# Kernel optimization log

Measured on AMD Instinct MI355X. Metric: run time of the kernel, lower is better.

Reference implementation:

```python
"""One inference step of a 2-layer hybrid decoder trunk with Hymba-style parallel head groups.

Each layer: sandwich RMSNorm around (i) a token-mixing sub-layer whose single combined input
projection feeds four parallel mixers (multi-scale causal pooling | Conformer convolution module |
chunked causal spatial-gating MLP | short gated convolution), concatenated into one output
projection, and (ii) a dense squared-ReLU MLP. Prompt and sample requests share all weights.

Inputs:
  x_prompt    (BATCH, SEQ, D_MODEL)          positions 0..SEQ-1 (new sequences)
  x_sample    (DEC_BATCH, DEC_SEQ, D_MODEL)  positions PAST_LEN..PAST_LEN+DEC_SEQ-1
  state_pool  (DEPTH, DEC_BATCH, POOL_BUF, GROUP_WIDTH)       last 15 pooling-mixer input rows
  state_conv  (DEPTH, DEC_BATCH, CONV_WIDTH-1, GROUP_WIDTH)   last 30 GLU outputs (depthwise conv input)
  state_short (DEPTH, DEC_BATCH, SHORT_WIDTH-1, GROUP_WIDTH)  last 2 gated rows C*h (short conv input)
  weights with a leading DEPTH axis.
Returns the tuple
  (y_prompt (BATCH, SEQ, D_MODEL),
   y_sample (DEC_BATCH, DEC_SEQ, D_MODEL),
   new_pool_prompt  (DEPTH, BATCH, 15, 256),      new_pool_sample  (DEPTH, DEC_BATCH, 15, 256),
   new_conv_prompt  (DEPTH, BATCH, 30, 256),      new_conv_sample  (DEPTH, DEC_BATCH, 30, 256),
   new_short_prompt (DEPTH, BATCH, 2, 256),       new_short_sample (DEPTH, DEC_BATCH, 2, 256),
   chunk_v_sample   (DEPTH, DEC_BATCH, DEC_SEQ, 256))  normalised v rows opening the new 128-chunk
"""
import jax, jax.numpy as jnp
from jax import lax

D_MODEL = 1024
BATCH = 8
SEQ = 2048
DEPTH = 2
DEC_BATCH = 128
DEC_SEQ = 4
PAST_LEN = 16384

MIX_WIDTH = D_MODEL
N_MIXERS = 4
GROUP_WIDTH = MIX_WIDTH // N_MIXERS
N_SUB = 4
SUB_DIM = GROUP_WIDTH // N_SUB
POOL_WINDOWS = (2, 4, 8, 16)
POOL_BUF = max(POOL_WINDOWS) - 1
CONV_WIDTH = 31
SHORT_WIDTH = 3
CHUNK = 128
D_FF = 4 * D_MODEL
EPS = 1e-6
IN_WIDTH = GROUP_WIDTH * (1 + 2 + 2 + 3)


def rms_norm(x, g):
    xf = x.astype(jnp.float32)
    y = xf * lax.rsqrt(jnp.mean(xf * xf, axis=-1, keepdims=True) + EPS)
    return (y * g.astype(jnp.float32)).astype(x.dtype)


def layer_norm(x, g, b):
    xf = x.astype(jnp.float32)
    mu = jnp.mean(xf, axis=-1, keepdims=True)
    xc = xf - mu
    var = jnp.mean(xc * xc, axis=-1, keepdims=True)
    y = xc * lax.rsqrt(var + EPS) * g.astype(jnp.float32) + b.astype(jnp.float32)
    return y.astype(x.dtype)


def causal_depthwise_conv(x, buf, w):
    """x (B,T,C), buf (B,K-1,C) previous inputs, w (K,C); y[t] = sum_k w[k] * in[t-K+1+k]."""
    ext = jnp.concatenate([buf.astype(x.dtype), x], axis=1)
    k = w.shape[0]
    y = lax.conv_general_dilated(ext, w.astype(ext.dtype)[:, None, :], window_strides=(1,),
                                 padding="VALID", dimension_numbers=("NWC", "WIO", "NWC"),
                                 feature_group_count=x.shape[-1])
    return y, ext[:, ext.shape[1] - (k - 1):]


def pool_mixer(a, buf, pos0, w_pool, scale):
    """Multi-scale trailing mean pooling minus identity, per-group linear map, per-channel scale.
    a (B,T,256), buf (B,15,256), w_pool (4,64,64), scale (256,)."""
    bn, t, _ = a.shape
    p = POOL_BUF
    ext = jnp.concatenate([buf.astype(jnp.float32), a.astype(jnp.float32)], axis=1)
    cs = jnp.concatenate([jnp.zeros((bn, 1, GROUP_WIDTH), jnp.float32),
                          jnp.cumsum(ext, axis=1)], axis=1)
    pos = pos0 + jnp.arange(t)
    cur = ext[:, p:]
    outs = []
    for gi, w in enumerate(POOL_WINDOWS):
        sl = slice(gi * SUB_DIM, (gi + 1) * SUB_DIM)
        win_sum = cs[:, p + 1:p + 1 + t, sl] - cs[:, p + 1 - w:p + 1 - w + t, sl]
        cnt = jnp.minimum(w, pos + 1).astype(jnp.float32)[None, :, None]
        outs.append(win_sum / cnt - cur[..., sl])
    d = jnp.stack(outs, axis=2)
    y = jnp.einsum("btgc,gcd->btgd", d, w_pool.astype(jnp.float32)).reshape(bn, t, GROUP_WIDTH)
    y = y * scale.astype(jnp.float32)
    return y.astype(a.dtype), ext[:, ext.shape[1] - p:].astype(a.dtype)


def conformer_conv(z, buf, conv_w, conv_b, ln_g, ln_b):
    """GLU -> causal depthwise conv (31) -> per-head LayerNorm -> swish. z (B,T,512)."""
    p, gate = jnp.split(z, 2, axis=-1)
    g = p * jax.nn.sigmoid(gate)
    c, new_buf = causal_depthwise_conv(g, buf, conv_w)
    c = c + conv_b
    bn, t, _ = c.shape
    c = layer_norm(c.reshape(bn, t, N_SUB, SUB_DIM), ln_g.reshape(N_SUB, SUB_DIM),
                   ln_b.reshape(N_SUB, SUB_DIM))
    return jax.nn.silu(c).reshape(bn, t, GROUP_WIDTH), new_buf


def chunk_spatial_gating(z, ln_g, ln_b, w_s, b_s):
    """u * (W_s v + b) within 128-aligned chunks, W_s lower-triangular per head. z (B,T,512).
    The first local row is a chunk start (positions 0 and PAST_LEN are multiples of CHUNK)."""
    bn, t, _ = z.shape
    u, v = jnp.split(z, 2, axis=-1)
    v = layer_norm(v.reshape(bn, t, N_SUB, SUB_DIM), ln_g.reshape(N_SUB, SUB_DIM),
                   ln_b.reshape(N_SUB, SUB_DIM))
    n_chunks = -(-t // CHUNK)
    pad = n_chunks * CHUNK - t
    vp = jnp.pad(v, ((0, 0), (0, pad), (0, 0), (0, 0))).reshape(bn, n_chunks, CHUNK, N_SUB, SUB_DIM)
    mask = jnp.tril(jnp.ones((CHUNK, CHUNK), dtype=bool))
    w_causal = jnp.where(mask[None], w_s, jnp.zeros((), w_s.dtype))
    s = jnp.einsum("hts,bnshd->bnthd", w_causal, vp) + jnp.transpose(b_s)[None, None, :, :, None]
    s = s.reshape(bn, n_chunks * CHUNK, N_SUB, SUB_DIM)[:, :t].reshape(bn, t, GROUP_WIDTH)
    return u * s, v.reshape(bn, t, GROUP_WIDTH)


def short_gated_conv(z, buf, w):
    """B * conv3(C * h), z (B,T,768) = [B | C | h]."""
    bg, cg, h = jnp.split(z, 3, axis=-1)
    c, new_buf = causal_depthwise_conv(cg * h, buf, w)
    return bg * c, new_buf


def decoder_layer(x, pos0, pool_buf, conv_buf, short_buf, g_mix_pre, g_mix_post, g_ffn_pre,
                  g_ffn_post, w_in, w_out, w_pool, pool_scale, conv_w, conv_b, conv_ln_g,
                  conv_ln_b, sgu_ln_g, sgu_ln_b, sgu_w, sgu_b, short_w, w_up, w_down):
    gw = GROUP_WIDTH
    h = rms_norm(x, g_mix_pre)
    z = h @ w_in
    y_a, nb_pool = pool_mixer(z[..., :gw], pool_buf, pos0, w_pool, pool_scale)
    y_b, nb_conv = conformer_conv(z[..., gw:3 * gw], conv_buf, conv_w, conv_b, conv_ln_g, conv_ln_b)
    y_c, v_rows = chunk_spatial_gating(z[..., 3 * gw:5 * gw], sgu_ln_g, sgu_ln_b, sgu_w, sgu_b)
    y_d, nb_short = short_gated_conv(z[..., 5 * gw:], short_buf, short_w)
    o = jnp.concatenate([y_a, y_b, y_c, y_d], axis=-1) @ w_out
    x = x + rms_norm(o, g_mix_post)
    f = rms_norm(x, g_ffn_pre)
    f = jnp.square(jax.nn.relu(f @ w_up)) @ w_down
    x = x + rms_norm(f, g_ffn_post)
    return x, nb_pool, nb_conv, nb_short, v_rows


def setup_inputs(seed: int = 0) -> dict:
    key = jax.random.key(seed)
    ks = jax.random.split(key, 24)

    def nrm(k, shape, scale):
        return jax.random.normal(k, shape, jnp.float32) * scale

    return {
        "x_prompt": nrm(ks[0], (BATCH, SEQ, D_MODEL), 1.0),
        "x_sample": nrm(ks[1], (DEC_BATCH, DEC_SEQ, D_MODEL), 1.0),
        "state_pool": nrm(ks[2], (DEPTH, DEC_BATCH, POOL_BUF, GROUP_WIDTH), 1.0),
        "state_conv": nrm(ks[3], (DEPTH, DEC_BATCH, CONV_WIDTH - 1, GROUP_WIDTH), 0.5),
        "state_short": nrm(ks[4], (DEPTH, DEC_BATCH, SHORT_WIDTH - 1, GROUP_WIDTH), 1.0),
        "norm_mix_pre": 1.0 + nrm(ks[5], (DEPTH, D_MODEL), 0.1),
        "norm_mix_post": 1.0 + nrm(ks[6], (DEPTH, D_MODEL), 0.1),
        "norm_ffn_pre": 1.0 + nrm(ks[7], (DEPTH, D_MODEL), 0.1),
        "norm_ffn_post": 1.0 + nrm(ks[8], (DEPTH, D_MODEL), 0.1),
        "w_in": nrm(ks[9], (DEPTH, D_MODEL, IN_WIDTH), D_MODEL ** -0.5),
        "w_out": nrm(ks[10], (DEPTH, MIX_WIDTH, D_MODEL), MIX_WIDTH ** -0.5),
        "w_pool": nrm(ks[11], (DEPTH, N_SUB, SUB_DIM, SUB_DIM), SUB_DIM ** -0.5),
        "pool_scale": 1.0 + nrm(ks[12], (DEPTH, GROUP_WIDTH), 0.1),
        "conv_w": nrm(ks[13], (DEPTH, CONV_WIDTH, GROUP_WIDTH), CONV_WIDTH ** -0.5),
        "conv_b": nrm(ks[14], (DEPTH, GROUP_WIDTH), 0.01),
        "conv_ln_g": 1.0 + nrm(ks[15], (DEPTH, GROUP_WIDTH), 0.1),
        "conv_ln_b": nrm(ks[16], (DEPTH, GROUP_WIDTH), 0.01),
        "sgu_ln_g": 1.0 + nrm(ks[17], (DEPTH, GROUP_WIDTH), 0.1),
        "sgu_ln_b": nrm(ks[18], (DEPTH, GROUP_WIDTH), 0.01),
        "sgu_w": nrm(ks[19], (DEPTH, N_SUB, CHUNK, CHUNK), CHUNK ** -0.5),
        "sgu_b": 1.0 + nrm(ks[20], (DEPTH, N_SUB, CHUNK), 0.1),
        "short_w": nrm(ks[21], (DEPTH, SHORT_WIDTH, GROUP_WIDTH), SHORT_WIDTH ** -0.5),
        "w_ffn_up": nrm(ks[22], (DEPTH, D_MODEL, D_FF), D_MODEL ** -0.5),
        "w_ffn_down": nrm(ks[23], (DEPTH, D_FF, D_MODEL), D_FF ** -0.5),
    }


def reference(x_prompt, x_sample, state_pool, state_conv, state_short, norm_mix_pre,
              norm_mix_post, norm_ffn_pre, norm_ffn_post, w_in, w_out, w_pool, pool_scale,
              conv_w, conv_b, conv_ln_g, conv_ln_b, sgu_ln_g, sgu_ln_b, sgu_w, sgu_b, short_w,
              w_ffn_up, w_ffn_down):
    bp = x_prompt.shape[0]
    yp = x_prompt
    ys = x_sample
    pool_p, pool_s, conv_p, conv_s, short_p, short_s, v_s = [], [], [], [], [], [], []
    for l in range(DEPTH):
        params = (norm_mix_pre[l], norm_mix_post[l], norm_ffn_pre[l], norm_ffn_post[l], w_in[l],
                  w_out[l], w_pool[l], pool_scale[l], conv_w[l], conv_b[l], conv_ln_g[l],
                  conv_ln_b[l], sgu_ln_g[l], sgu_ln_b[l], sgu_w[l], sgu_b[l], short_w[l],
                  w_ffn_up[l], w_ffn_down[l])
        yp, pa, pb, pd, _ = decoder_layer(
            yp, 0,
            jnp.zeros((bp, POOL_BUF, GROUP_WIDTH), yp.dtype),
            jnp.zeros((bp, CONV_WIDTH - 1, GROUP_WIDTH), yp.dtype),
            jnp.zeros((bp, SHORT_WIDTH - 1, GROUP_WIDTH), yp.dtype),
            *params)
        ys, sa, sb, sd, sv = decoder_layer(ys, PAST_LEN, state_pool[l], state_conv[l],
                                           state_short[l], *params)
        pool_p.append(pa); pool_s.append(sa)
        conv_p.append(pb); conv_s.append(sb)
        short_p.append(pd); short_s.append(sd)
        v_s.append(sv)
    return (yp, ys, jnp.stack(pool_p), jnp.stack(pool_s), jnp.stack(conv_p), jnp.stack(conv_s),
            jnp.stack(short_p), jnp.stack(short_s), jnp.stack(v_s))
```

## Files before the change

kernel.hip:

```cpp
#include <hip/hip_runtime.h>
#include <hip/hip_cooperative_groups.h>
#include <cstdio>
#include <cstdint>
namespace pg8 {
#define PG8_LAS __attribute__((address_space(3)))
typedef unsigned short bf16_t;
typedef short bf16x8 __attribute__((ext_vector_type(8)));
typedef float f32x4 __attribute__((ext_vector_type(4)));
typedef unsigned u32x4 __attribute__((ext_vector_type(4)));
constexpr int KPAD = 64;
constexpr int BM = 256, BK = 64, HALF = 128, HTB = HALF * BK * 2  , STAGE_BYTES = 8 * HTB, NXCD = 8, WGM = 1;

__host__ __device__ __forceinline__ int lds_byte(int r, int c) { const int st = (r >> 4) * 2 + (c >> 5), rr = r & 15, cc = c & 31, ob = rr * 64 + cc * 2; return st * 1024 + (ob ^ (((ob >> 9) & 1) << 5)); }
__host__ __device__ __forceinline__ void stage_rc(int b, int& R, int& C) { const int st = b / 1024, sb = b % 1024, swz = sb ^ (((sb >> 9) & 1) << 5); R = (st >> 1) * 16 + swz / 64; C = (st & 1) * 32 + (swz % 64) / 2; }
__host__ __device__ __forceinline__ int perm32(int rho) { const int n = rho >> 4, i = rho & 15; return 8 * (i >> 2) + 4 * n + (i & 3); }

struct Unit { int pm, pn; };
struct Gemm { const bf16_t* A; const bf16_t* Bt; int M, N, K, lda, ldb; };

struct StaticOrder {
    int nM, nN, nwg, G, c;
    __host__ __device__ void init(int M, int N, int G_, int c_) { nM = M / BM; nN = N / BM; nwg = nM * nN; G = G_; c = c_; }
    __host__ __device__ bool next(int i, Unit& u) const {
        const long L = (long)i * G + c; if (L >= nwg) return false;
// ... 168 lines not shown
#define APAD 0
#endif
constexpr int DP = DM + APAD;
#ifndef OPAD
#define OPAD 0
#endif
constexpr int OP = DM + OPAD;
constexpr int FP = FF + HPAD;
constexpr int MP = 16384, MS = 512, MT = MP + MS;
constexpr int SEQ = 2048, NBP = 8, NSB = 128, ST = 4, DEPTH = 2;
constexpr float EPS = 1e-6f;
constexpr size_t MiB = 1u << 20;
constexpr size_t WS_SGUW = 1 * MiB;
constexpr size_t WS_W = 2 * MiB, W_LAYER = 24 * MiB, W_IN = 0, W_OUT = 9 * MiB / 2, W_UP = 7 * MiB, W_DN = 31 * MiB / 2;
constexpr size_t WS_XN = 50 * MiB, WS_O = 84 * MiB, WS_H = 120 * MiB, WS_Z = 120 * MiB, WS_CAT = 189 * MiB, WS_RS = 254 * MiB  , WS_END = 255 * MiB;
static_assert(WS_Z + (size_t)16896 * ZP * 2 <= WS_CAT && WS_XN + (size_t)16896 * DP * 2 <= WS_O && WS_CAT + (size_t)16896 * DP * 2 <= WS_H + (size_t)16896 * FP * 2 && WS_H + (size_t)16896 * FP * 2 <= WS_END, "d_ws map");
constexpr int LDS_BYTES = 147456;
constexpr int MISC_OFF = LDS_BYTES - 256;
constexpr size_t WS_CTL = 0, CTL_ZERO_BYTES = 16 * 1024;
constexpr int WAVE_SCR = 17408;
constexpr size_t OUT_Y = 0;
constexpr size_t OUT_POOL_P = (size_t)MT * DM;
constexpr size_t OUT_POOL_S = OUT_POOL_P + (size_t)DEPTH * NBP * 15 * GW;
constexpr size_t OUT_CONV_P = OUT_POOL_S + (size_t)DEPTH * NSB * 15 * GW;
constexpr size_t OUT_CONV_S = OUT_CONV_P + (size_t)DEPTH * NBP * 30 * GW;
constexpr size_t OUT_SHORT_P = OUT_CONV_S + (size_t)DEPTH * NSB * 30 * GW;
constexpr size_t OUT_SHORT_S = OUT_SHORT_P + (size_t)DEPTH * NBP * 2 * GW;
constexpr size_t OUT_V_S = OUT_SHORT_S + (size_t)DEPTH * NSB * 2 * GW;
constexpr size_t OUT_END = OUT_V_S + (size_t)DEPTH * NSB * ST * GW;

__device__ __forceinline__ float bf2f(bf16 b) { return __uint_as_float(((unsigned)b) << 16); }
__device__ __forceinline__ unsigned f2bf(float f) { unsigned u = __float_as_uint(f); return (u + 0x7fffu + ((u >> 16) & 1u)) >> 16; }
__device__ __forceinline__ unsigned pk2(float lo, float hi) { return f2bf(lo) | (f2bf(hi) << 16); }
template <int CTRL, int ROWMASK> __device__ __forceinline__ float dpp_get(float v) { return __int_as_float(__builtin_amdgcn_update_dpp(0, __float_as_int(v), CTRL, ROWMASK, 0xF, false)); }
__device__ __forceinline__ float sum8(float v) { v += dpp_get<0xB1, 0xF>(v); v += dpp_get<0x4E, 0xF>(v); v += dpp_get<0x141, 0xF>(v); return v; }
__device__ __forceinline__ float wave_sum(float v) {
    v = sum8(v); v += dpp_get<0x140, 0xF>(v); v += dpp_get<0x142, 0xA>(v); v += dpp_get<0x143, 0xC>(v);
    return __int_as_float(__builtin_amdgcn_readlane(__float_as_int(v), 63));
}
__device__ __forceinline__ void unpack8(const v4u w, float (&f)[8]) {
    f[0] = __uint_as_float(w.x << 16); f[1] = __uint_as_float(w.x & 0xffff0000u); f[2] = __uint_as_float(w.y << 16); f[3] = __uint_as_float(w.y & 0xffff0000u);
    f[4] = __uint_as_float(w.z << 16); f[5] = __uint_as_float(w.z & 0xffff0000u); f[6] = __uint_as_float(w.w << 16); f[7] = __uint_as_float(w.w & 0xffff0000u); }
__device__ __forceinline__ v4u pack8(const float (&f)[8]) { v4u w; w.x = pg8::cvt_pk_bf16(f[0], f[1]); w.y = pg8::cvt_pk_bf16(f[2], f[3]); w.z = pg8::cvt_pk_bf16(f[4], f[5]); w.w = pg8::cvt_pk_bf16(f[6], f[7]); return w; }
__device__ __forceinline__ v4u ld16(const bf16* p) { return *(const v4u*)p; }
__device__ __forceinline__ float sigm(float x) { return __builtin_amdgcn_rcpf(1.f + __builtin_amdgcn_exp2f(-1.44269504f * x)); }
#define LDS_WAIT() asm volatile("s_waitcnt lgkmcnt(0)" ::: "memory")

__device__ __forceinline__ void transpose_item(const float* __restrict__ W, int K, int N, bf16* __restrict__ WT, const float* __restrict__ gk, LAS float* scr, int item, int lane) {
    const int nblk = N / 32, kb = item / nblk, nb = item % nblk, k0 = 64 * kb, n0 = 32 * nb;
#pragma unroll 8
    for (int i = 0; i < 32; ++i) { const int kk = 2 * i + (lane >> 5); float v = W[(size_t)(k0 + kk) * N + n0 + (lane & 31)]; if (gk) v *= gk[k0 + kk]; scr[kk * 33 + (lane & 31)] = v; }
    LDS_WAIT();
    const int c = lane & 7;
#pragma unroll
    for (int j = 0; j < 4; ++j) { const int n = (lane >> 3) + 8 * j; const LAS float* s = scr + (8 * c) * 33 + n;
        v4u o; o.x = pk2(s[0 * 33], s[1 * 33]); o.y = pk2(s[2 * 33], s[3 * 33]); o.z = pk2(s[4 * 33], s[5 * 33]); o.w = pk2(s[6 * 33], s[7 * 33]);
        *(v4u*)(WT + (size_t)(n0 + n) * K + k0 + 8 * c) = o; }
    LDS_WAIT();
}
struct TrDesc { const float* W; bf16* WT; const float* gk; int K, N, k0, n0; };
__device__ __forceinline__ void tr_load(float (&v)[32], const TrDesc& d, int lane) {
    const float* p = d.W + (size_t)(d.k0 + (lane >> 5)) * d.N + d.n0 + (lane & 31);
#pragma unroll
    for (int i = 0; i < 32; ++i) v[i] = p[(size_t)(2 * i) * d.N];
}
__device__ __forceinline__ void tr_store(const float (&v)[32], const TrDesc& d, LAS float* scr, int lane) {
#pragma unroll
    for (int i = 0; i < 32; ++i) { const int kk = 2 * i + (lane >> 5); float x = v[i]; if (d.gk) x *= d.gk[d.k0 + kk]; scr[kk * 33 + (lane & 31)] = x; }
    LDS_WAIT();
    const int c = lane & 7;
#pragma unroll
    for (int j = 0; j < 4; ++j) { const int n = (lane >> 3) + 8 * j; const LAS float* s = scr + (8 * c) * 33 + n;
        v4u o; o.x = pg8::cvt_pk_bf16(s[0 * 33], s[1 * 33]); o.y = pg8::cvt_pk_bf16(s[2 * 33], s[3 * 33]); o.z = pg8::cvt_pk_bf16(s[4 * 33], s[5 * 33]); o.w = pg8::cvt_pk_bf16(s[6 * 33], s[7 * 33]);
        *(v4u*)(d.WT + (size_t)(d.n0 + n) * (d.K + WPAD) + d.k0 + 8 * c) = o; }
    LDS_WAIT();
}
__device__ __forceinline__ void fold_item(const float* __restrict__ W, bf16* __restrict__ WT, const float* __restrict__ wp, const float* __restrict__ ps, LAS float* scr, int item4, int lane) {
    const int K = DM, N = DM; const int item = item4 >> 2, q = item4 & 3; const int nblk = N / 32, g = item / nblk, nb = item % nblk, k0 = 64 * g, n0 = 32 * nb;
    LAS float* scr2 = scr + 64 * 33;
#pragma unroll 8
    for (int i = 0; i < 32; ++i) { const int kk = 2 * i + (lane >> 5); scr[kk * 33 + (lane & 31)] = W[(size_t)(k0 + kk) * N + n0 + (lane & 31)] * ps[k0 + kk]; }
    LDS_WAIT();
    const int n = lane & 31;
#pragma unroll 1
    for (int i = 0; i < 8; ++i) { const int kl = 2 * i + (lane >> 5), kk = 16 * q + kl; const float* wr = wp + (size_t)(g * 64 + kk) * 64; float a = 0.f;
#pragma unroll 16
        for (int d = 0; d < 64; ++d) a += wr[d] * scr[d * 33 + n];
        scr2[kl * 33 + n] = a; }
    LDS_WAIT();
    { const int ch = lane >> 5; const LAS float* s = scr2 + (8 * ch) * 33 + n;
        v4u o; o.x = pk2(s[0 * 33], s[1 * 33]); o.y = pk2(s[2 * 33], s[3 * 33]); o.z = pk2(s[4 * 33], s[5 * 33]); o.w = pk2(s[6 * 33], s[7 * 33]);
        *(v4u*)(WT + (size_t)(n0 + n) * (K + WPAD) + k0 + 16 * q + 8 * ch) = o; }
    LDS_WAIT();
}
__device__ __forceinline__ void rms_row_to_bf16(const float* __restrict__ xrow, bf16* __restrict__ orow, float* __restrict__ rsp, int lane) {
    const f32x4* xr = (const f32x4*)xrow + lane;
    f32x4 v[4]; float s = 0.f;
#pragma unroll
    for (int j = 0; j < 4; ++j) { v[j] = xr[64 * j]; s += (v[j].x * v[j].x + v[j].y * v[j].y) + (v[j].z * v[j].z + v[j].w * v[j].w); }
    const float rstd = rsqrtf(wave_sum(s) * (1.f / DM) + EPS);
    if (lane == 0) *rsp = rstd;
    v2u* o8 = (v2u*)orow + lane;
#pragma unroll
    for (int j = 0; j < 4; ++j) { v2u o; o.x = pg8::cvt_pk_bf16(v[j].x, v[j].y); o.y = pg8::cvt_pk_bf16(v[j].z, v[j].w); o8[64 * j] = o; }
}
struct EwRow { v2u x[4]; v2u o[4]; };
__device__ __forceinline__ f32x4 unpack4(const v2u w) { return (f32x4){__uint_as_float(w.x << 16), __uint_as_float(w.x & 0xffff0000u), __uint_as_float(w.y << 16), __uint_as_float(w.y & 0xffff0000u)}; }
__device__ __forceinline__ void ew_load(EwRow& r, const bf16* __restrict__ xrow16, const bf16* __restrict__ orow, int lane) {
    const v2u* xr = (const v2u*)xrow16 + lane; const v2u* orr = (const v2u*)orow + lane;
#pragma unroll
    for (int j = 0; j < 4; ++j) { r.x[j] = xr[64 * j]; r.o[j] = orr[64 * j]; }
}
__device__ __forceinline__ void ew_finish(const EwRow& r, const f32x4 (&gg)[4], float* __restrict__ Xrow32, bf16* __restrict__ Xrow16, bool dst16, float* __restrict__ rsp, bool write_xn, int lane) {
    f32x4 o[4], x[4]; float so = 0.f;
#pragma unroll
    for (int j = 0; j < 4; ++j) { o[j] = unpack4(r.o[j]); so += (o[j].x * o[j].x + o[j].y * o[j].y) + (o[j].z * o[j].z + o[j].w * o[j].w); }
    const float rs = rsqrtf(wave_sum(so) * (1.f / DM) + EPS); float s1 = 0.f;
#pragma unroll
    for (int j = 0; j < 4; ++j) { x[j] = unpack4(r.x[j]) + o[j] * rs * gg[j]; s1 += (x[j].x * x[j].x + x[j].y * x[j].y) + (x[j].z * x[j].z + x[j].w * x[j].w); }
    if (dst16) { v2u* Xr = (v2u*)Xrow16 + lane;
#pragma unroll
        for (int j = 0; j < 4; ++j) { v2u w; w.x = pg8::cvt_pk_bf16(x[j].x, x[j].y); w.y = pg8::cvt_pk_bf16(x[j].z, x[j].w); Xr[64 * j] = w; } }
    else { f32x4* Xr = (f32x4*)Xrow32 + lane;
#pragma unroll
        for (int j = 0; j < 4; ++j) Xr[64 * j] = x[j]; }
    if (write_xn) { const float r1 = rsqrtf(wave_sum(s1) * (1.f / DM) + EPS); if (lane == 0) *rsp = r1; }
}

template <bool SAMPLE>
__device__ __forceinline__ void pool_unit(const bf16* __restrict__ Z, bf16* __restrict__ CAT, const float* __restrict__ state, float* __restrict__ newp,
                                          int seq, int t0, int nrows, int g, int lane) {
    const int c = g * 64 + lane, w = 2 << g;
    const size_t rowbase = SAMPLE ? (size_t)MP + (size_t)seq * ST : (size_t)seq * SEQ;
    const bf16* zc = Z + rowbase * ZP + c;
    const float* st = state + (size_t)seq * 15 * GW + c;
#define POOL_A(e) ((e) >= 0 ? bf2f(zc[(size_t)(e) * ZP]) : (SAMPLE ? st[(15 + (e)) * GW] : 0.f))
    float S = 0.f;
    for (int j = 1; j < w; ++j) S += POOL_A(t0 - j);
#pragma unroll 4
    for (int t = t0; t < t0 + nrows; ++t) {
        const float a = POOL_A(t); S += a;
        const float cnt = SAMPLE ? (float)w : (float)(t + 1 < w ? t + 1 : w);
        CAT[(rowbase + t) * DP + c] = (bf16)f2bf(S / cnt - a);
        const int e = t - w + 1; S -= POOL_A(e);
    }
    const int T = SAMPLE ? ST : SEQ;
    if (t0 + nrows == T) {
        for (int j = 0; j < 15; ++j) { const int e = T - 15 + j; newp[((size_t)seq * 15 + j) * GW + c] = POOL_A(e); }
    }
#undef POOL_A
}
template <int W>
__device__ __forceinline__ void pool_sample_unit(const bf16* __restrict__ Z, bf16* __restrict__ CAT, const float* __restrict__ state, float* __restrict__ newp, int seq, int g, int lane) {
    const int c = g * 64 + lane;
    const size_t rowbase = (size_t)MP + (size_t)seq * ST;
    float ext[15 + ST];
#pragma unroll
    for (int j = 0; j < 15; ++j) ext[j] = state[((size_t)seq * 15 + j) * GW + c];
#pragma unroll
    for (int t = 0; t < ST; ++t) ext[15 + t] = bf2f(Z[(rowbase + t) * ZP + c]);
#pragma unroll
    for (int t = 0; t < ST; ++t) { float S = 0.f;
#pragma unroll
        for (int i = 0; i < W; ++i) S += ext[15 + t - i];
        CAT[(rowbase + t) * DP + c] = (bf16)f2bf(S * (1.f / W) - ext[15 + t]); }
#pragma unroll
    for (int j = 0; j < 15; ++j) newp[((size_t)seq * 15 + j) * GW + c] = ext[ST + j];
}
template <bool SAMPLE>
__device__ __forceinline__ void short_unit(const bf16* __restrict__ Z, bf16* __restrict__ CAT, const float* __restrict__ state, float* __restrict__ news,
                                           const float* __restrict__ sw, int seq, int t0, int nrows, int h, int lane) {
    const int c = h * 64 + lane;
    const size_t rowbase = SAMPLE ? (size_t)MP + (size_t)seq * ST : (size_t)seq * SEQ;
    const bf16* zc = Z + rowbase * ZP + c;
    const float* st = state + (size_t)seq * 2 * GW + c;
    const float w0 = sw[c], w1 = sw[GW + c], w2 = sw[2 * GW + c];
#define SH_E(e) ((e) >= 0 ? bf2f(zc[(size_t)(e) * ZP + 1536]) * bf2f(zc[(size_t)(e) * ZP + 1792]) : (SAMPLE ? st[(2 + (e)) * GW] : 0.f))
    float e2 = SH_E(t0 - 2), e1 = SH_E(t0 - 1);
#pragma unroll 4
    for (int t = t0; t < t0 + nrows; ++t) {
        const float e0 = SH_E(t); const float bg = bf2f(zc[(size_t)t * ZP + 1280]);
        CAT[(rowbase + t) * DP + 768 + c] = (bf16)f2bf(bg * (w0 * e2 + w1 * e1 + w2 * e0));
        e2 = e1; e1 = e0;
    }
    const int T = SAMPLE ? ST : SEQ;
    if (t0 + nrows == T) { news[((size_t)seq * 2 + 0) * GW + c] = e2; news[((size_t)seq * 2 + 1) * GW + c] = e1; }
#undef SH_E
// ... 313 lines not shown
        constexpr int NC2 = KW / 64;
        bf16x8 fa[3][2][4], fb[3][2][NT];
#define SG_LD(buf, c) do { _Pragma("unroll") for (int s_ = 0; s_ < 2; ++s_) { \
            _Pragma("unroll") for (int m = 0; m < 4; ++m) fa[buf][s_][m] = *(const bf16x8*)(ap + (size_t)m * 16 * lda + (c) * 64 + s_ * 32); \
            _Pragma("unroll") for (int n = 0; n < NT; ++n) fb[buf][s_][n] = *(const bf16x8*)(bp + (size_t)n * 16 * ldb + (c) * 64 + s_ * 32); } } while (0)
        SG_LD(0, 0); SG_LD(1, 1);
        __builtin_amdgcn_sched_barrier(0);
#pragma unroll
        for (int c = 0; c < NC2; ++c) {
            if (c + 2 < NC2) SG_LD((c + 2) % 3, c + 2);
            __builtin_amdgcn_sched_barrier(0);
#pragma unroll
            for (int s_ = 0; s_ < 2; ++s_)
#pragma unroll
                for (int m = 0; m < 4; ++m)
#pragma unroll
                    for (int n = 0; n < NT; ++n) acc[m][n] = __builtin_amdgcn_mfma_f32_16x16x32_bf16(fa[c % 3][s_][m], fb[c % 3][s_][n], acc[m][n], 0, 0, 0);
            __builtin_amdgcn_sched_barrier(0);
        }
#undef SG_LD
    }
    LAS float* P = (LAS float*)lds + wave * (64 * NC);
#pragma unroll
    for (int m = 0; m < 4; ++m)
#pragma unroll
        for (int n = 0; n < NT; ++n)
#pragma unroll
            for (int i = 0; i < 4; ++i) P[(m * 16 + fq * 4 + i) * NC + n * 16 + fr] = acc[m][n][i];
    __syncthreads();
    constexpr int EPT = 64 * NC / 512;
    const int e0 = tid * EPT, row = e0 / NC, col = e0 % NC;
    float r[EPT];
#pragma unroll
    for (int j = 0; j < EPT; ++j) r[j] = 0.f;
#pragma unroll
    for (int w = 0; w < 8; ++w) { const LAS f32x4* q = (const LAS f32x4*)((LAS float*)lds + w * (64 * NC) + e0);
#pragma unroll
        for (int j = 0; j < EPT / 4; ++j) { const f32x4 v = q[j]; r[4 * j] += v[0]; r[4 * j + 1] += v[1]; r[4 * j + 2] += v[2]; r[4 * j + 3] += v[3]; } }
    if (rs) { const float sc = rs[m0 + row];
#pragma unroll
        for (int j = 0; j < EPT; ++j) r[j] *= sc; }
    if (ACT == 1) {
#pragma unroll
        for (int j = 0; j < EPT; ++j) { const float t = fmaxf(r[j], 0.f); r[j] = t * t; } }
    bf16* op = O + (size_t)(m0 + row) * ldc + n0 + col;
    if (EPT == 8) { v4u w; w.x = pk2(r[0], r[1]); w.y = pk2(r[2], r[3]); w.z = pk2(r[4 % EPT], r[5 % EPT]); w.w = pk2(r[6 % EPT], r[7 % EPT]); *(v4u*)op = w; }
    else { v2u w; w.x = pk2(r[0], r[1]); w.y = pk2(r[2], r[3]); *(v2u*)op = w; }
    __syncthreads();
}

#define SMALL_TN(j, ntn) ((((j) >> 8) * 32 + ((j) & 7) * 4 + (((j) >> 3) & 3)))
constexpr int NPH = 15;
#ifndef REP_PRO
#define REP_PRO 1
#endif
#ifndef REP_GEMM
#define REP_GEMM 1
#endif
#ifndef REP_MIX
#define REP_MIX 1
#endif
#ifndef REP_SYNC
#define REP_SYNC 1
#endif
struct Args { const float* in[24]; float* out; unsigned char* ws; int ph_lo, ph_hi; };
__global__ void __launch_bounds__(NWAVES * 64, 2) hybrid_fwd(Args args) {
    extern __shared__ __attribute__((aligned(16))) unsigned char lds_raw[];
    LAS unsigned char* lds = (LAS unsigned char*)lds_raw;
    volatile LAS unsigned* MISC = (volatile LAS unsigned*)(lds + MISC_OFF);
    if (threadIdx.x < 64) MISC[threadIdx.x] = 0u;
    __syncthreads();
    (void)xcd_barrier_post((unsigned*)(args.ws + WS_CTL), MISC + 8);
    for (int ph = args.ph_lo; ph < args.ph_hi;) {
        int tid = threadIdx.x; asm volatile("" : "+v"(tid));
        const int lane = tid & 63, wave = __builtin_amdgcn_readfirstlane(tid >> 6);
        const int G = gridDim.x; const int bx = blockIdx.x;
        unsigned char* ws = args.ws;
        if (ph == 0) {
            const int vcu = (G % 8 == 0) ? (bx % 8) * (G / 8) + bx / 8 : bx; const int gw = vcu * NWAVES + wave, NGW = G * NWAVES;
            LAS float* scr = (LAS float*)(lds + wave * WAVE_SCR);
            bf16* XN = (bf16*)(ws + WS_XN); bf16* SGW = (bf16*)(ws + WS_SGUW);
            constexpr int I_FOLD = 4 * (DM / 32), I_OUT = (DM / 64) * (DM / 32) - I_FOLD, I_IN = (DM / 64) * (INW / 32), I_UP = (DM / 64) * (FF / 32), I_DN = (FF / 64) * (DM / 32);
            constexpr int I_LAYER = I_OUT + I_IN + I_UP + I_DN, I_ALL = DEPTH * I_LAYER;
            for (int it = gw; it < DEPTH * I_FOLD * 4; it += NGW) { const int l = it / (I_FOLD * 4), r = it % (I_FOLD * 4);
                fold_item(args.in[10] + (size_t)l * DM * DM, (bf16*)(ws + WS_W + (size_t)l * W_LAYER + W_OUT), args.in[11] + (size_t)l * 4 * 64 * 64, args.in[12] + (size_t)l * GW, scr, r, lane); }
#define TR_DECODE(it_, d_) do { const int l_ = (it_) / I_LAYER; int r_ = (it_) % I_LAYER; unsigned char* wl_ = ws + WS_W + (size_t)l_ * W_LAYER; int nblk_; \
                if (r_ < I_OUT) { r_ += I_FOLD; d_.W = args.in[10] + (size_t)l_ * DM * DM; d_.WT = (bf16*)(wl_ + W_OUT); d_.gk = nullptr; d_.K = DM; d_.N = DM; } \
                else if ((r_ -= I_OUT) < I_IN) { d_.W = args.in[9] + (size_t)l_ * DM * INW; d_.WT = (bf16*)(wl_ + W_IN); d_.gk = args.in[5] + (size_t)l_ * DM; d_.K = DM; d_.N = INW; } \
                else if ((r_ -= I_IN) < I_UP) { d_.W = args.in[22] + (size_t)l_ * DM * FF; d_.WT = (bf16*)(wl_ + W_UP); d_.gk = args.in[7] + (size_t)l_ * DM; d_.K = DM; d_.N = FF; } \
                else { r_ -= I_UP; d_.W = args.in[23] + (size_t)l_ * FF * DM; d_.WT = (bf16*)(wl_ + W_DN); d_.gk = nullptr; d_.K = FF; d_.N = DM; } \
                nblk_ = d_.N / 32; d_.k0 = 64 * (r_ / nblk_); d_.n0 = 32 * (r_ % nblk_); } while (0)
            { const int TSTEP = NGW; int it = NGW - 1 - gw;
              if (it >= 0 && it < I_ALL) {
                TrDesc dc; TR_DECODE(it, dc);
                float va[32], vb[32];
                tr_load(va, dc, lane);
#pragma unroll 1
                for (;;) {
                    const int itn = it + TSTEP; const bool more = itn < I_ALL;
                    TrDesc dn; { const int q = more ? itn : it; TR_DECODE(q, dn); }
                    tr_load(vb, dn, lane);
                    tr_store(va, dc, scr, lane);
                    if (!more) break;
#pragma unroll
                    for (int i = 0; i < 32; ++i) va[i] = vb[i];
                    dc = dn; it = itn;
                }
              }
            }
#undef TR_DECODE
            for (int m = gw; m < MT; m += NGW) rms_row_to_bf16(m < MP ? args.in[0] + (size_t)m * DM : args.in[1] + (size_t)(m - MP) * DM, (bf16*)args.out + (size_t)m * 2 * DM, (float*)(ws + WS_RS) + m, lane);
            for (int e = bx * (NWAVES * 64) + tid; e < DEPTH * 4 * 128 * 128; e += G * NWAVES * 64) { const int t = (e >> 7) & 127, s = e & 127; SGW[e] = (bf16)(s <= t ? f2bf(args.in[19][e]) : 0u); }
        } else {
            const int l = (ph - 1) / 7, k = (ph - 1) - 7 * l;
            unsigned char* wl = ws + WS_W + (size_t)l * W_LAYER;
            if (k == 0 || k == 2 || k == 5) {
                const bf16* A = k == 0 ? (const bf16*)args.out : (const bf16*)(ws + (k == 2 ? WS_CAT : WS_H));
                const bf16* Bt = (const bf16*)(wl + (k == 0 ? W_IN : k == 2 ? W_OUT : W_DN));
                bf16* O = (bf16*)(ws + (k == 0 ? WS_Z : WS_O));
                const int N = k == 0 ? INW : DM, K = k == 5 ? FF : DM;
                pg8::Gemm g{A, Bt, MP, N, K, k == 5 ? FP : k == 0 ? 2 * DM : DP, K + WPAD}; pg8::StaticOrder S; S.init(MP, N, G, bx);
                pg8::EpiBf16<0> E{O, k == 0 ? ZP : OP, k == 0 ? (const float*)(ws + WS_RS) : nullptr};
                pg8::gemm_phase<pg8::EpiBf16<0>, pg8::StaticOrder, true, true>(lds, g, S, E, tid);
                if (k == 0) { for (int j = bx; j < (MS / 64) * (INW / 64); j += G) small_gemm_tile<4, 0, DM>(lds, A, Bt, O, ZP, 2 * DM, DM + WPAD, (const float*)(ws + WS_RS), MP + ((j >> 5) & 7) * 64, SMALL_TN(j, INW / 64) * 64, tid); }
                else { for (int j = bx; j < (MS / 64) * (DM / 32); j += G) { if (k == 2) small_gemm_tile<2, 0, DM>(lds, A, Bt, O, OP, DP, DM + WPAD, nullptr, MP + ((j >> 5) & 7) * 64, SMALL_TN(j, DM / 32) * 32, tid); else small_gemm_tile<2, 0, FF>(lds, A, Bt, O, OP, FP, FF + WPAD, nullptr, MP + ((j >> 5) & 7) * 64, SMALL_TN(j, DM / 32) * 32, tid); } }
            } else if (k == 4) {
                pg8::Gemm g{(const bf16*)args.out, (const bf16*)(wl + W_UP), MP, FF, DM, 2 * DM, DM + WPAD}; pg8::StaticOrder S; S.init(MP, FF, G, bx);
                pg8::EpiBf16<1> E{(bf16*)(ws + WS_H), FP, (const float*)(ws + WS_RS)};
                pg8::gemm_phase<pg8::EpiBf16<1>, pg8::StaticOrder, true, true>(lds, g, S, E, tid);
                for (int j = bx; j < (MS / 64) * (FF / 64); j += G) small_gemm_tile<4, 1, DM>(lds, (const bf16*)args.out, (const bf16*)(wl + W_UP), (bf16*)(ws + WS_H), FP, 2 * DM, DM + WPAD, (const float*)(ws + WS_RS), MP + ((j >> 5) & 7) * 64, SMALL_TN(j, FF / 64) * 64, tid);
            } else if (k == 1) {
                const int vcu = (G % 8 == 0) ? (bx % 8) * (G / 8) + bx / 8 : bx; const int gw = vcu * NWAVES + wave, NGW = G * NWAVES;
                LAS float* scr = (LAS float*)(lds + wave * WAVE_SCR);
                const bf16* ZB = (const bf16*)(ws + WS_Z); bf16* CAT = (bf16*)(ws + WS_CAT); const bf16* SGW = (const bf16*)(ws + WS_SGUW) + (size_t)l * 4 * 128 * 128;
                float* out = args.out;
                constexpr int NU_SGU = 512, NU_CONV = 2048, NU_SEG = 1024, NU_SMP = 2048, NU = NU_SGU + NU_CONV + 2 * NU_SEG + NU_SMP;
#pragma unroll 1
                for (int ui = 0; ; ++ui) {
                    int u;
                    if (NGW != 2048) { u = ui * NGW + gw; if (u >= NU) break; }
                    else { if (ui >= 4) break;
                        if (gw < 512) { if (ui == 0) u = gw; else if (ui == 1) u = NU_SGU + 1536 + gw; else break; }
                        else { const int g5 = gw - 512; if (ui == 0) u = NU_SGU + g5; else { const int sidx = (ui - 1) * 1536 + g5; if (sidx >= 2 * NU_SEG + NU_SMP) break; u = NU_SGU + NU_CONV + sidx; } } }
                    int lane = tid & 63; asm volatile("" : "+v"(lane));
                    if (u < NU_SGU) { sgu_unit(ZB, CAT, SGW, args.in[17] + (size_t)l * GW, args.in[18] + (size_t)l * GW, args.in[20] + (size_t)l * 4 * 128, u >> 2, u & 3, (LAS bf16*)scr, lane); continue; }
                    int r = u - NU_SGU;
                    if (r < NU_CONV) { const int seg = r >> 2, h = r & 3, seq = seg >> 6, t0 = (seg & 63) * 32;
                        conv_unit_p(ZB, CAT, out + OUT_CONV_P + (size_t)l * NBP * 30 * GW, args.in[13] + (size_t)l * 31 * GW, args.in[14] + (size_t)l * GW, args.in[15] + (size_t)l * GW, args.in[16] + (size_t)l * GW, seq, t0, h, scr, lane);
                        continue; }
                    r -= NU_CONV;
                    if (r < 2 * NU_SEG) { const int ty = r / NU_SEG, q = r % NU_SEG, seg = q >> 2, h = q & 3, seq = seg >> 5, t0 = (seg & 31) * 64;
                        if (ty == 0) { float* np = out + OUT_POOL_P + (size_t)l * NBP * 15 * GW;
                            if (h == 0) pool_unit_p<2>(ZB, CAT, np, seq, t0, h, lane); else if (h == 1) pool_unit_p<4>(ZB, CAT, np, seq, t0, h, lane);
                            else if (h == 2) pool_unit_p<8>(ZB, CAT, np, seq, t0, h, lane); else pool_unit_p<16>(ZB, CAT, np, seq, t0, h, lane); }
                        else short_unit_p(ZB, CAT, out + OUT_SHORT_P + (size_t)l * NBP * 2 * GW, args.in[21] + (size_t)l * 3 * GW, seq, t0, h, lane);
                        continue; }
                    r -= 2 * NU_SEG;
                    { const int ty = r >> 9, q = r & 511, seq = q >> 2, h = q & 3;
                        if (ty == 0) conv_unit<true>(ZB, CAT, args.in[3] + (size_t)l * NSB * 30 * GW, out + OUT_CONV_S + (size_t)l * NSB * 30 * GW, args.in[13] + (size_t)l * 31 * GW, args.in[14] + (size_t)l * GW, args.in[15] + (size_t)l * GW, args.in[16] + (size_t)l * GW, seq, 0, ST, h, scr, lane);
                        else if (ty == 1) { const float* sp = args.in[2] + (size_t)l * NSB * 15 * GW; float* np = out + OUT_POOL_S + (size_t)l * NSB * 15 * GW;
                            if (h == 0) pool_sample_unit<2>(ZB, CAT, sp, np, seq, h, lane); else if (h == 1) pool_sample_unit<4>(ZB, CAT, sp, np, seq, h, lane); else if (h == 2) pool_sample_unit<8>(ZB, CAT, sp, np, seq, h, lane); else pool_sample_unit<16>(ZB, CAT, sp, np, seq, h, lane); }
                        else if (ty == 2) short_unit<true>(ZB, CAT, args.in[4] + (size_t)l * NSB * 2 * GW, out + OUT_SHORT_S + (size_t)l * NSB * 2 * GW, args.in[21] + (size_t)l * 3 * GW, seq, 0, ST, h, lane);
                        else sgu_sample_unit(ZB, CAT, args.in[19] + (size_t)l * 4 * 128 * 128, args.in[17] + (size_t)l * GW, args.in[18] + (size_t)l * GW, args.in[20] + (size_t)l * 4 * 128, out + OUT_V_S + (size_t)l * NSB * ST * GW, seq, h, lane); }
                }
            } else {
                const int vcu = (G % 8 == 0) ? (bx % 8) * (G / 8) + bx / 8 : bx; const int gw = vcu * NWAVES + wave, NGW = G * NWAVES;
                const float* g = args.in[k == 3 ? 6 : 8] + (size_t)l * DM;
                float* X = args.out; const bf16* OB = (const bf16*)(ws + WS_O); float* RS = (float*)(ws + WS_RS);
                const bool from_input = (l == 0 && k == 3), write_xn = !(l == DEPTH - 1 && k == 6);
                f32x4 gg[4];
#pragma unroll
                for (int j = 0; j < 4; ++j) gg[j] = ((const f32x4*)g + lane)[64 * j];
                const int m_lo = 0;
#define EW_X32(m) ((m) < MP ? args.in[0] + (size_t)(m) * DM : args.in[1] + (size_t)((m) - MP) * DM)
                bf16* X16 = (bf16*)args.out;
                const bool dst16 = write_xn;
                { EwRow r0, r1, r2;
                  const int ma = m_lo + gw;
                  if (ma < MT) {
                    ew_load(r0, X16 + (size_t)ma * 2 * DM, OB + (size_t)ma * OP, lane);
                    { const int mb = ma + NGW < MT ? ma + NGW : ma; ew_load(r1, X16 + (size_t)mb * 2 * DM, OB + (size_t)mb * OP, lane); }
#pragma unroll 1
                    for (int m = ma; m < MT; m += NGW) {
                        { const int mc = m + 2 * NGW < MT ? m + 2 * NGW : m; ew_load(r2, X16 + (size_t)mc * 2 * DM, OB + (size_t)mc * OP, lane); }
                        ew_finish(r0, gg, X + (size_t)m * DM, X16 + (size_t)m * 2 * DM, dst16, RS + m, write_xn, lane);
                        r0 = r1; r1 = r2;
                    }
                  }
                }
#undef EW_X32
            }
        }
        ++ph;
        if (ph < args.ph_hi) {
            if (args.ph_lo < 0) cg::this_grid().sync();
            else { XcdBarrier b; b.bar = (unsigned*)(args.ws + WS_CTL); b.x = xb_xcc_id(); b.st = (volatile LAS unsigned*)(lds + MISC_OFF) + 8; xcd_barrier(b); }
        }
    }
}

#ifndef MK_N_LAUNCHES
#define MK_N_LAUNCHES 1
#endif
extern "C" void kernel_launch(void* const* d_in, const int* in_sizes, int n_in, void* d_out, int out_size, void* d_ws, size_t ws_size, hipStream_t stream) {
    static int grid = 0;
    if (grid == 0) {
        if (n_in != 24 || (size_t)out_size != OUT_END || ws_size < WS_END) { fprintf(stderr, "kernel_launch: unexpected shapes (n_in %d out %d ws %zu)\n", n_in, out_size, ws_size); grid = -1; return; }
        int dev = 0, cus = 0, per_cu = 0;
        if (hipGetDevice(&dev) != hipSuccess || hipDeviceGetAttribute(&cus, hipDeviceAttributeMultiprocessorCount, dev) != hipSuccess) { grid = -1; return; }
        if (hipFuncSetAttribute((const void*)hybrid_fwd, hipFuncAttributeMaxDynamicSharedMemorySize, LDS_BYTES) != hipSuccess) { fprintf(stderr, "kernel_launch: hipFuncSetAttribute failed\n"); grid = -1; return; }
        if (hipOccupancyMaxActiveBlocksPerMultiprocessor(&per_cu, (const void*)hybrid_fwd, NWAVES * 64, LDS_BYTES) != hipSuccess || per_cu < 1) per_cu = 1;
        (void)hipGetLastError();
        grid = cus * per_cu;
    }
    if (grid < 0) return;
// ... 14 lines not shown
```

Before: 990.7 us.

## Stage fold weights in LDS, deepen prefetch, and rebalance wave-to-work mapping

The fold step now copies its 16x64 block of pooling weights into LDS once and reads it from there, instead of each lane reading those weights from global memory inside the inner dot-product loop. The weight-transpose loop and the RMS-norm row loop are changed to software pipelines two items deep, so two loads are in flight while the current item is stored. Global wave indices are remapped in phase 0 and in the mixer phase (k==1) so that each CU's waves are split across the different work classes rather than all landing on one class. These changes are meant to reduce global-load latency stalls and CU imbalance, at the cost of more registers held live per wave and extra LDS use in the fold step.

```diff
diff --git a/kernel.hip b/kernel.hip
--- a/kernel.hip
+++ b/kernel.hip
@@ -274,8 +274,13 @@
     for (int i = 0; i < 32; ++i) { const int kk = 2 * i + (lane >> 5); scr[kk * 33 + (lane & 31)] = W[(size_t)(k0 + kk) * N + n0 + (lane & 31)] * ps[k0 + kk]; }
     LDS_WAIT();
     const int n = lane & 31;
-#pragma unroll 1
-    for (int i = 0; i < 8; ++i) { const int kl = 2 * i + (lane >> 5), kk = 16 * q + kl; const float* wr = wp + (size_t)(g * 64 + kk) * 64; float a = 0.f;
+    LAS float* wpL = scr2 + 16 * 33;
+    { const f32x4* src = (const f32x4*)(wp + (size_t)(g * 64 + 16 * q) * 64) + lane;
+#pragma unroll
+      for (int j = 0; j < 4; ++j) *(LAS f32x4*)(wpL + 4 * lane + 256 * j) = src[64 * j]; }
+    LDS_WAIT();
+#pragma unroll 2
+    for (int i = 0; i < 8; ++i) { const int kl = 2 * i + (lane >> 5); const LAS float* wr = wpL + kl * 64; float a = 0.f;
 #pragma unroll 16
         for (int d = 0; d < 64; ++d) a += wr[d] * scr[d * 33 + n];
         scr2[kl * 33 + n] = a; }
@@ -285,16 +290,21 @@
         *(v4u*)(WT + (size_t)(n0 + n) * (K + WPAD) + k0 + 16 * q + 8 * ch) = o; }
     LDS_WAIT();
 }
-__device__ __forceinline__ void rms_row_to_bf16(const float* __restrict__ xrow, bf16* __restrict__ orow, float* __restrict__ rsp, int lane) {
+struct XRow { f32x4 v[4]; };
+__device__ __forceinline__ void xrow_load(XRow& r, const float* __restrict__ xrow, int lane) {
     const f32x4* xr = (const f32x4*)xrow + lane;
-    f32x4 v[4]; float s = 0.f;
-#pragma unroll
-    for (int j = 0; j < 4; ++j) { v[j] = xr[64 * j]; s += (v[j].x * v[j].x + v[j].y * v[j].y) + (v[j].z * v[j].z + v[j].w * v[j].w); }
+#pragma unroll
+    for (int j = 0; j < 4; ++j) r.v[j] = xr[64 * j];
+}
+__device__ __forceinline__ void xrow_finish(const XRow& r, bf16* __restrict__ orow, float* __restrict__ rsp, int lane) {
+    float s = 0.f;
+#pragma unroll
+    for (int j = 0; j < 4; ++j) s += (r.v[j].x * r.v[j].x + r.v[j].y * r.v[j].y) + (r.v[j].z * r.v[j].z + r.v[j].w * r.v[j].w);
     const float rstd = rsqrtf(wave_sum(s) * (1.f / DM) + EPS);
     if (lane == 0) *rsp = rstd;
     v2u* o8 = (v2u*)orow + lane;
 #pragma unroll
-    for (int j = 0; j < 4; ++j) { v2u o; o.x = pg8::cvt_pk_bf16(v[j].x, v[j].y); o.y = pg8::cvt_pk_bf16(v[j].z, v[j].w); o8[64 * j] = o; }
+    for (int j = 0; j < 4; ++j) { v2u o; o.x = pg8::cvt_pk_bf16(r.v[j].x, r.v[j].y); o.y = pg8::cvt_pk_bf16(r.v[j].z, r.v[j].w); o8[64 * j] = o; }
 }
 struct EwRow { v2u x[4]; v2u o[4]; };
 __device__ __forceinline__ f32x4 unpack4(const v2u w) { return (f32x4){__uint_as_float(w.x << 16), __uint_as_float(w.x & 0xffff0000u), __uint_as_float(w.y << 16), __uint_as_float(w.y & 0xffff0000u)}; }
@@ -774,7 +784,8 @@
             bf16* XN = (bf16*)(ws + WS_XN); bf16* SGW = (bf16*)(ws + WS_SGUW);
             constexpr int I_FOLD = 4 * (DM / 32), I_OUT = (DM / 64) * (DM / 32) - I_FOLD, I_IN = (DM / 64) * (INW / 32), I_UP = (DM / 64) * (FF / 32), I_DN = (FF / 64) * (DM / 32);
             constexpr int I_LAYER = I_OUT + I_IN + I_UP + I_DN, I_ALL = DEPTH * I_LAYER;
-            for (int it = gw; it < DEPTH * I_FOLD * 4; it += NGW) { const int l = it / (I_FOLD * 4), r = it % (I_FOLD * 4);
+            const int gwf = (NGW == 2048) ? (wave < 4 ? vcu * 4 + wave : 1024 + vcu * 4 + (wave - 4)) : gw;
+            for (int it = gwf; it < DEPTH * I_FOLD * 4; it += NGW) { const int l = it / (I_FOLD * 4), r = it % (I_FOLD * 4);
                 fold_item(args.in[10] + (size_t)l * DM * DM, (bf16*)(ws + WS_W + (size_t)l * W_LAYER + W_OUT), args.in[11] + (size_t)l * 4 * 64 * 64, args.in[12] + (size_t)l * GW, scr, r, lane); }
 #define TR_DECODE(it_, d_) do { const int l_ = (it_) / I_LAYER; int r_ = (it_) % I_LAYER; unsigned char* wl_ = ws + WS_W + (size_t)l_ * W_LAYER; int nblk_; \
                 if (r_ < I_OUT) { r_ += I_FOLD; d_.W = args.in[10] + (size_t)l_ * DM * DM; d_.WT = (bf16*)(wl_ + W_OUT); d_.gk = nullptr; d_.K = DM; d_.N = DM; } \
@@ -782,26 +793,37 @@
                 else if ((r_ -= I_IN) < I_UP) { d_.W = args.in[22] + (size_t)l_ * DM * FF; d_.WT = (bf16*)(wl_ + W_UP); d_.gk = args.in[7] + (size_t)l_ * DM; d_.K = DM; d_.N = FF; } \
                 else { r_ -= I_UP; d_.W = args.in[23] + (size_t)l_ * FF * DM; d_.WT = (bf16*)(wl_ + W_DN); d_.gk = nullptr; d_.K = FF; d_.N = DM; } \
                 nblk_ = d_.N / 32; d_.k0 = 64 * (r_ / nblk_); d_.n0 = 32 * (r_ % nblk_); } while (0)
-            { const int TSTEP = NGW; int it = NGW - 1 - gw;
+            { const int TSTEP = NGW; int it = NGW - 1 - gwf;
               if (it >= 0 && it < I_ALL) {
-                TrDesc dc; TR_DECODE(it, dc);
-                float va[32], vb[32];
-                tr_load(va, dc, lane);
+                TrDesc d0, d1, d2; TR_DECODE(it, d0);
+                float va[32], vb[32], vc[32];
+                tr_load(va, d0, lane);
+                { const int q = it + TSTEP < I_ALL ? it + TSTEP : it; TR_DECODE(q, d1); }
+                tr_load(vb, d1, lane);
 #pragma unroll 1
-                for (;;) {
-                    const int itn = it + TSTEP; const bool more = itn < I_ALL;
-                    TrDesc dn; { const int q = more ? itn : it; TR_DECODE(q, dn); }
-                    tr_load(vb, dn, lane);
-                    tr_store(va, dc, scr, lane);
-                    if (!more) break;
-#pragma unroll
-                    for (int i = 0; i < 32; ++i) va[i] = vb[i];
-                    dc = dn; it = itn;
+                for (; it < I_ALL; it += TSTEP) {
+                    { const int q = it + 2 * TSTEP < I_ALL ? it + 2 * TSTEP : it; TR_DECODE(q, d2); }
+                    tr_load(vc, d2, lane);
+                    tr_store(va, d0, scr, lane);
+#pragma unroll
+                    for (int i = 0; i < 32; ++i) { va[i] = vb[i]; vb[i] = vc[i]; }
+                    d0 = d1; d1 = d2;
                 }
               }
             }
 #undef TR_DECODE
-            for (int m = gw; m < MT; m += NGW) rms_row_to_bf16(m < MP ? args.in[0] + (size_t)m * DM : args.in[1] + (size_t)(m - MP) * DM, (bf16*)args.out + (size_t)m * 2 * DM, (float*)(ws + WS_RS) + m, lane);
+#define X_SRC(m) ((m) < MP ? args.in[0] + (size_t)(m) * DM : args.in[1] + (size_t)((m) - MP) * DM)
+            if (gw < MT) { XRow x0, x1, x2;
+                xrow_load(x0, X_SRC(gw), lane);
+                { const int mb = gw + NGW < MT ? gw + NGW : gw; xrow_load(x1, X_SRC(mb), lane); }
+#pragma unroll 1
+                for (int m = gw; m < MT; m += NGW) {
+                    { const int mc = m + 2 * NGW < MT ? m + 2 * NGW : m; xrow_load(x2, X_SRC(mc), lane); }
+                    xrow_finish(x0, (bf16*)args.out + (size_t)m * 2 * DM, (float*)(ws + WS_RS) + m, lane);
+                    x0 = x1; x1 = x2;
+                } }
+#undef X_SRC
+
             for (int e = bx * (NWAVES * 64) + tid; e < DEPTH * 4 * 128 * 128; e += G * NWAVES * 64) { const int t = (e >> 7) & 127, s = e & 127; SGW[e] = (bf16)(s <= t ? f2bf(args.in[19][e]) : 0u); }
         } else {
             const int l = (ph - 1) / 7, k = (ph - 1) - 7 * l;
@@ -822,7 +844,8 @@
                 pg8::gemm_phase<pg8::EpiBf16<1>, pg8::StaticOrder, true, true>(lds, g, S, E, tid);
                 for (int j = bx; j < (MS / 64) * (FF / 64); j += G) small_gemm_tile<4, 1, DM>(lds, (const bf16*)args.out, (const bf16*)(wl + W_UP), (bf16*)(ws + WS_H), FP, 2 * DM, DM + WPAD, (const float*)(ws + WS_RS), MP + ((j >> 5) & 7) * 64, SMALL_TN(j, FF / 64) * 64, tid);
             } else if (k == 1) {
-                const int vcu = (G % 8 == 0) ? (bx % 8) * (G / 8) + bx / 8 : bx; const int gw = vcu * NWAVES + wave, NGW = G * NWAVES;
+                const int vcu = (G % 8 == 0) ? (bx % 8) * (G / 8) + bx / 8 : bx; const int NGW = G * NWAVES;
+                const int gw = (NGW == 2048) ? (wave < 2 ? vcu * 2 + wave : 512 + vcu * 6 + (wave - 2)) : vcu * NWAVES + wave;
                 LAS float* scr = (LAS float*)(lds + wave * WAVE_SCR);
                 const bf16* ZB = (const bf16*)(ws + WS_Z); bf16* CAT = (bf16*)(ws + WS_CAT); const bf16* SGW = (const bf16*)(ws + WS_SGUW) + (size_t)l * 4 * 128 * 128;
                 float* out = args.out;
```

After: 977.7 us. About the same (-1.3%).
